# Kernel tuning notes

Hardware: AMD Instinct MI355X
Metric: run time of the kernel (lower is better)

## Reference

```python
import jax
import jax.numpy as jnp
from jax import lax
import numpy as np

D_MODEL = 1024
BATCH = 2
SEQ = 8192
DEPTH = 4

GRID_W = 64
CTX_LEN = 256
EPS = 1e-6

POOL_WIDTH = 512
POOL_WINDOWS = (2, 4, 8, 16)
POOL_GROUP = POOL_WIDTH // len(POOL_WINDOWS)

HY_WIDTH = 512
HY_EMB = 33
HY_BANDS = (HY_EMB - 1) // 2
HY_FILTER_HIDDEN = 64

MLA_HEADS = 8
QK_NOPE = 64
QK_ROPE = 32
QK_DIM = QK_NOPE + QK_ROPE
V_HEAD = 64
Q_LORA = 384
KV_LORA = 256
MLA_SCALE = QK_DIM ** -0.5
ROPE_BASE = 10000.0
Q_BLOCK = 128

D_FF = 4 * D_MODEL
N_BRANCH = 3
N_MOD = 6

OFF_POOL = 0
OFF_HY = OFF_POOL + POOL_WIDTH
OFF_Q = OFF_HY + 3 * HY_WIDTH
OFF_KV = OFF_Q + Q_LORA
OFF_GATE = OFF_KV + KV_LORA + QK_ROPE
D_IN = OFF_GATE + N_BRANCH * D_MODEL


def rmsnorm(x, g):
    xf = x.astype(jnp.float32)
    y = xf * lax.rsqrt(jnp.mean(xf * xf, axis=-1, keepdims=True) + EPS)
    return (y * g.astype(jnp.float32)).astype(x.dtype)


def axial_rope_tables(n_rows):
    f32 = jnp.float32
    rows = jnp.repeat(jnp.arange(n_rows, dtype=f32), GRID_W)
    cols = jnp.tile(jnp.arange(GRID_W, dtype=f32), n_rows)
    half = QK_ROPE // 2
    inv = ROPE_BASE ** (-jnp.arange(0, half, 2, dtype=f32) / half)
    ar = rows[:, None] * inv
    ac = cols[:, None] * inv
    ang = jnp.concatenate([ar, ar, ac, ac], axis=-1)
    return jnp.cos(ang), jnp.sin(ang)


def apply_axial_rope(x, cos, sin):
    q = QK_ROPE // 4
    rot = jnp.concatenate([-x[..., q:2 * q], x[..., :q], -x[..., 3 * q:], x[..., 2 * q:3 * q]], axis=-1)
    return x * cos.astype(x.dtype) + rot * sin.astype(x.dtype)


def pool_mixer(p, w_group, scale):
    f32 = jnp.float32
    b_, L, _ = p.shape
    pf = p.astype(f32)
    cs = jnp.concatenate([jnp.zeros((b_, 1, POOL_WIDTH), f32), jnp.cumsum(pf, axis=1)], axis=1)
    t = jnp.arange(L)
    outs = []
    for gi, w in enumerate(POOL_WINDOWS):
        lo = jnp.clip(t - w // 2, 0, L)
        hi = jnp.clip(t + w // 2, 0, L)
        sl = slice(gi * POOL_GROUP, (gi + 1) * POOL_GROUP)
        csg = cs[:, :, sl]
        mean = (jnp.take(csg, hi, axis=1) - jnp.take(csg, lo, axis=1)) / (hi - lo).astype(f32)[None, :, None]
        outs.append(mean - pf[:, :, sl])
    u = jnp.stack(outs, axis=2).astype(p.dtype)
    u = jnp.einsum('blgc,gcd->blgd', u, w_group).reshape(b_, L, POOL_WIDTH)
    return u * scale


def short_conv(u, w, b):
    up = jnp.pad(u, ((0, 0), (1, 1), (0, 0)))
    return up[:, :-2] * w[0] + up[:, 1:-1] * w[1] + up[:, 2:] * w[2] + b


def hyena_filter(L, w1, b1, freq1, w2, b2, freq2, w3, decay):
    f32 = jnp.float32
    t = jnp.linspace(0.0, 1.0, L, dtype=f32)[:, None]
    omega = 2.0 * np.pi * jnp.arange(L, dtype=f32)[:, None] / L
    bands = jnp.linspace(1e-4, HY_BANDS - 1, HY_BANDS, dtype=f32)[None, :]
    z = jnp.concatenate([t, jnp.cos(omega * bands), -jnp.sin(omega * bands)], axis=-1)
    hid = jnp.sin(freq1.astype(f32) * (z @ w1.astype(f32) + b1.astype(f32)))
    hid = jnp.sin(freq2.astype(f32) * (hid @ w2.astype(f32) + b2.astype(f32)))
    h = (hid @ w3.astype(f32)).reshape(L, 2, HY_WIDTH)
    h = h * jnp.exp(-t[:, :, None] * jnp.abs(decay.astype(f32)))
    h_fwd, h_bwd = h[:, 0], h[1:, 1]
    l1 = jnp.sum(jnp.abs(h_fwd), axis=0) + jnp.sum(jnp.abs(h_bwd), axis=0)
    filt = jnp.concatenate([h_fwd, jnp.zeros((1, HY_WIDTH), f32), h_bwd[::-1]], axis=0)
    return filt / l1


def long_conv(u, filt):
    L = u.shape[1]
    u_f = jnp.fft.rfft(u.astype(jnp.float32), n=2 * L, axis=1)
    f_f = jnp.fft.rfft(filt, n=2 * L, axis=0)
    y = jnp.fft.irfft(u_f * f_f[None], n=2 * L, axis=1)[:, :L]
    return y.astype(u.dtype)


def hyena_mixer(u, lp):
    L = u.shape[1]
    x0, x1, v = jnp.split(short_conv(u, lp['hy_conv_w'], lp['hy_conv_b']), 3, axis=-1)
    filt = hyena_filter(L, lp['hy_f_w1'], lp['hy_f_b1'], lp['hy_f_freq1'], lp['hy_f_w2'],
                        lp['hy_f_b2'], lp['hy_f_freq2'], lp['hy_f_w3'], lp['hy_decay'])
    zv = v * x1
    return x0 * (long_conv(zv, filt) + zv * lp['hy_bias'])


def mla_query(c_q, q_norm_g, w_uq, cos, sin):
    b_, L, _ = c_q.shape
    q = (rmsnorm(c_q, q_norm_g) @ w_uq).reshape(b_, L, MLA_HEADS, QK_DIM)
    if cos is None:
        return q
    q_pe = apply_axial_rope(q[..., QK_NOPE:], cos[None, :, None, :], sin[None, :, None, :])
    return jnp.concatenate([q[..., :QK_NOPE], q_pe], axis=-1)


def mla_kv(c_kv, kv_norm_g, w_ukv, cos, sin):
    b_, L, _ = c_kv.shape
    kv = (rmsnorm(c_kv[..., :KV_LORA], kv_norm_g) @ w_ukv).reshape(b_, L, MLA_HEADS, QK_NOPE + V_HEAD)
    k_nope, v = kv[..., :QK_NOPE], kv[..., QK_NOPE:]
    k_pe = c_kv[..., KV_LORA:]
    if cos is not None:
        k_pe = apply_axial_rope(k_pe, cos[None], sin[None])
    k_pe = jnp.broadcast_to(k_pe[:, :, None, :], (b_, L, MLA_HEADS, QK_ROPE))
    return jnp.concatenate([k_nope, k_pe], axis=-1), v


def attend(q, k, v):
    s = jnp.einsum('bqhd,bkhd->bhqk', q, k).astype(jnp.float32) * MLA_SCALE
    p = jax.nn.softmax(s, axis=-1).astype(v.dtype)
    return jnp.einsum('bhqk,bkhd->bqhd', p, v)


def blocked_attend(q, k, v):
    b_, L, H, dk = q.shape
    qb = q.reshape(b_, L // Q_BLOCK, Q_BLOCK, H, dk).transpose(1, 0, 2, 3, 4)
    ob = lax.map(lambda qi: attend(qi, k, v), qb)
    return ob.transpose(1, 0, 2, 3, 4).reshape(b_, L, H, V_HEAD)


def token_mix(proj, k_ctx, v_ctx, lp, cos, sin):
    b_, L, _ = proj.shape
    ga, gb, gc = jnp.split(jax.nn.sigmoid(proj[..., OFF_GATE:]), N_BRANCH, axis=-1)
    a = pool_mixer(proj[..., OFF_POOL:OFF_HY], lp['pool_w'], lp['pool_scale']) @ lp['pool_out']
    b = hyena_mixer(proj[..., OFF_HY:OFF_Q], lp) @ lp['hy_out']
    q = mla_query(proj[..., OFF_Q:OFF_KV], lp['q_norm_g'], lp['w_uq'], cos, sin)
    if cos is None:
        o = attend(q, k_ctx, v_ctx)
    else:
        k_lat, v_lat = mla_kv(proj[..., OFF_KV:OFF_GATE], lp['kv_norm_g'], lp['w_ukv'], cos, sin)
        o = blocked_attend(q, jnp.concatenate([k_ctx, k_lat], axis=1), jnp.concatenate([v_ctx, v_lat], axis=1))
    cm = o.reshape(b_, L, MLA_HEADS * V_HEAD) @ lp['w_o']
    return (ga * a + gb * b + gc * cm) @ lp['w_out']


def sq_relu_mlp(x, w1, w2):
    return jnp.square(jax.nn.relu(x @ w1)) @ w2


def setup_inputs(seed: int = 0) -> dict:
    key = jax.random.key(seed)
    ks = iter(jax.random.split(key, 40))
    f32 = jnp.float32

    def nrm(shape, s):
        return jax.random.normal(next(ks), shape, f32) * s

    def gain(shape):
        return 1.0 + nrm(shape, 0.02)

    L_ = DEPTH
    return {
        'x': nrm((BATCH, SEQ, D_MODEL), 1.0),
        'c': nrm((BATCH, D_MODEL), 1.0),
        'ctx': nrm((BATCH, CTX_LEN, D_MODEL), 1.0),
        'c_ctx': nrm((D_MODEL,), 1.0),
        'w_mod': nrm((L_, D_MODEL, N_MOD * D_MODEL), 0.5 * D_MODEL ** -0.5),
        'b_mod': nrm((L_, N_MOD * D_MODEL), 0.02),
        'norm1_g': gain((L_, D_MODEL)),
        'norm2_g': gain((L_, D_MODEL)),
        'w_in': nrm((L_, D_MODEL, D_IN), D_MODEL ** -0.5),
        'pool_w': nrm((L_, len(POOL_WINDOWS), POOL_GROUP, POOL_GROUP), POOL_GROUP ** -0.5),
        'pool_scale': 1.0 + nrm((L_, POOL_WIDTH), 0.1),
        'pool_out': nrm((L_, POOL_WIDTH, D_MODEL), POOL_WIDTH ** -0.5),
        'hy_conv_w': nrm((L_, 3, 3 * HY_WIDTH), 3 ** -0.5),
        'hy_conv_b': nrm((L_, 3 * HY_WIDTH), 0.02),
        'hy_f_w1': nrm((L_, HY_EMB, HY_FILTER_HIDDEN), HY_EMB ** -0.5),
        'hy_f_b1': nrm((L_, HY_FILTER_HIDDEN), 0.1),
        'hy_f_freq1': 1.0 + nrm((L_, HY_FILTER_HIDDEN), 0.1),
        'hy_f_w2': nrm((L_, HY_FILTER_HIDDEN, HY_FILTER_HIDDEN), HY_FILTER_HIDDEN ** -0.5),
        'hy_f_b2': nrm((L_, HY_FILTER_HIDDEN), 0.1),
        'hy_f_freq2': 1.0 + nrm((L_, HY_FILTER_HIDDEN), 0.1),
        'hy_f_w3': nrm((L_, HY_FILTER_HIDDEN, 2 * HY_WIDTH), HY_FILTER_HIDDEN ** -0.5),
        'hy_decay': jax.random.uniform(next(ks), (L_, 2, HY_WIDTH), f32, 3.0, 15.0),
        'hy_bias': nrm((L_, HY_WIDTH), 0.5),
        'hy_out': nrm((L_, HY_WIDTH, D_MODEL), HY_WIDTH ** -0.5),
        'q_norm_g': gain((L_, Q_LORA)),
        'w_uq': nrm((L_, Q_LORA, MLA_HEADS * QK_DIM), Q_LORA ** -0.5),
        'kv_norm_g': gain((L_, KV_LORA)),
        'w_ukv': nrm((L_, KV_LORA, MLA_HEADS * (QK_NOPE + V_HEAD)), KV_LORA ** -0.5),
        'w_o': nrm((L_, MLA_HEADS * V_HEAD, D_MODEL), (MLA_HEADS * V_HEAD) ** -0.5),
        'w_out': nrm((L_, D_MODEL, D_MODEL), D_MODEL ** -0.5),
        'w_ff1': nrm((L_, D_MODEL, D_FF), D_MODEL ** -0.5),
        'w_ff2': nrm((L_, D_FF, D_MODEL), D_FF ** -0.5),
        'final_g': gain((D_MODEL,)),
    }


def reference(x, c, ctx, c_ctx, w_mod, b_mod, norm1_g, norm2_g, w_in, pool_w, pool_scale, pool_out,
              hy_conv_w, hy_conv_b, hy_f_w1, hy_f_b1, hy_f_freq1, hy_f_w2, hy_f_b2, hy_f_freq2, hy_f_w3,
              hy_decay, hy_bias, hy_out, q_norm_g, w_uq, kv_norm_g, w_ukv, w_o, w_out, w_ff1, w_ff2,
              final_g):
    ROWS = x.shape[1] // GRID_W
    cos, sin = axial_rope_tables(ROWS)
    s_lat = jax.nn.silu(c)
    s_ctx = jax.nn.silu(c_ctx)
    h, hc = x, ctx
    for l in range(DEPTH):
        lp = {
            'pool_w': pool_w[l], 'pool_scale': pool_scale[l], 'pool_out': pool_out[l],
            'hy_conv_w': hy_conv_w[l], 'hy_conv_b': hy_conv_b[l],
            'hy_f_w1': hy_f_w1[l], 'hy_f_b1': hy_f_b1[l], 'hy_f_freq1': hy_f_freq1[l],
            'hy_f_w2': hy_f_w2[l], 'hy_f_b2': hy_f_b2[l], 'hy_f_freq2': hy_f_freq2[l],
            'hy_f_w3': hy_f_w3[l], 'hy_decay': hy_decay[l], 'hy_bias': hy_bias[l], 'hy_out': hy_out[l],
            'q_norm_g': q_norm_g[l], 'w_uq': w_uq[l], 'kv_norm_g': kv_norm_g[l], 'w_ukv': w_ukv[l],
            'w_o': w_o[l], 'w_out': w_out[l],
        }
        last = l == DEPTH - 1
        sh1, sc1, g1, sh2, sc2, g2 = jnp.split((s_lat @ w_mod[l] + b_mod[l])[:, None, :], N_MOD, axis=-1)
        mod_c = s_ctx @ w_mod[l] + b_mod[l]
        sh1c, sc1c = mod_c[:D_MODEL], mod_c[D_MODEL:2 * D_MODEL]
        xn = rmsnorm(h, norm1_g[l]) * (1 + sc1) + sh1
        xnc = rmsnorm(hc, norm1_g[l]) * (1 + sc1c) + sh1c
        if last:
            proj_c = None
            ckv_c = xnc @ w_in[l][:, OFF_KV:OFF_GATE]
# ... rest of the reference not shown
```

## Files before the change

### kernel.hip

```cpp
#include <hip/hip_runtime.h>
#include <hip/hip_cooperative_groups.h>
#include <cstdio>
namespace cg = cooperative_groups;

typedef unsigned short u16;
using bf16x8 = __attribute__((ext_vector_type(8))) short;
using f32x4 = __attribute__((ext_vector_type(4))) float;
using f32x16 = __attribute__((ext_vector_type(16))) float;

constexpr int D = 1024, SEQ = 8192, CTX = 256, SP = 8448, MROWS = 16896, NMT = 66;
constexpr int DIN = 5792, DINP = 5888, DFF = 4096;
constexpr int OFF_HY = 512, OFF_Q = 2048, OFF_KV = 2432, OFF_GATE = 2720;
constexpr int NT = 512;
constexpr float EPS = 1e-6f;

constexpr size_t WS_H = 0;
constexpr size_t WS_PROJ = WS_H + (size_t)MROWS * D * 4;
constexpr size_t WS_U = WS_PROJ + (size_t)MROWS * DINP * 2;
constexpr size_t WS_Y = WS_U + (size_t)MROWS * 512 * 2;
constexpr size_t WS_O = WS_Y + (size_t)MROWS * 512 * 2;
constexpr size_t WS_Q = WS_O + (size_t)MROWS * 512 * 2;
constexpr size_t WS_K = WS_Q + (size_t)16 * SP * 96 * 2;
constexpr size_t WS_VT = WS_K + (size_t)16 * SP * 96 * 2;
constexpr size_t WS_ZV = WS_VT + (size_t)16 * 64 * SP * 2;
// ... 332 lines not shown
    }
    GATE_LOAD(3);
#undef GATE_LOAD
#pragma unroll
    for (int m = 0; m < 4; ++m)
#pragma unroll
      for (int n = 0; n < 4; ++n)
#pragma unroll
        for (int j = 0; j < 4; ++j) {
          const unsigned w = gpk[m][n][j >> 1];
          const float gv = __uint_as_float((j & 1) ? (w & 0xffff0000u) : (w << 16));
          tot[m][n][j] += acc[m][n][j] / (1.f + __expf(-gv));
          acc[m][n][j] = 0.f;
        }
  }
  u16* mixb = (u16*)(p.ws + WS_ZV);
#pragma unroll
  for (int m = 0; m < 4; ++m)
#pragma unroll
    for (int n = 0; n < 4; ++n)
#pragma unroll
      for (int j = 0; j < 4; ++j)
        mixb[(size_t)(brow + wr * 64 + m * 16 + fq * 4 + j) * D + bcol + wc * 64 + n * 16 + fr] = f2bf(tot[m][n][j]);
#undef SA
#undef SB
#undef MIX_STAGE
}

__device__ __forceinline__ void tile_map(int t, int nM, int nN, int& pm, int& pn) {
  int nwg = nM * nN, wgid = t;
  {
    int q = nwg / 8, r = nwg % 8, xcd = wgid % 8, off = wgid / 8;
    wgid = (xcd < r ? xcd * (q + 1) : r * (q + 1) + (xcd - r) * q) + off;
  }
  int nig = 8 * nN, gid = wgid / nig, fm = gid * 8, gsz = min(nM - fm, 8);
  pm = fm + ((wgid % nig) % gsz);
  pn = (wgid % nig) / gsz;
}

__device__ __forceinline__ void p0_misc(const Ctx& p) {
  const int gtid = blockIdx.x * NT + tid_l(), gn = gridDim.x * NT;
  float4* h4 = (float4*)(p.ws + WS_H);
  const float4* x4 = (const float4*)pin(p, 0);
  const float4* c4 = (const float4*)pin(p, 2);
  for (int i = gtid; i < MROWS * 256; i += gn) {
    int m = i >> 8, q = i & 255, b = m / SP, pos = m - b * SP;
    float4 v = (pos < CTX) ? c4[(size_t)(b * CTX + pos) * 256 + q] : x4[(size_t)(b * SEQ + pos - CTX) * 256 + q];
    h4[i] = v;
  }
  float2* rope = (float2*)(p.ws + WS_ROPE);
  for (int i = gtid; i < 1024; i += gn) {
    int idx = i >> 3, f = i & 7;
    float inv = powf(10000.f, -(float)f / 8.f);
    float a = (float)idx * inv;
    rope[i] = make_float2(cosf(a), sinf(a));
  }
  {
    u16* w3t = (u16*)(p.ws + WS_W3T);
    const float* w3 = pin(p, 20);
    for (int i = gtid; i < 4 * 1024 * 64; i += gn) { int l = i >> 16, c2 = (i >> 6) & 1023, k = i & 63; w3t[i] = f2bf(w3[((size_t)l * 64 + k) * 1024 + c2]); }
  }
  float2* tw = (float2*)(p.ws + WS_TW);
  for (int i = gtid; i < 16384; i += gn) {
    float s, c;
    sincospif(-(float)i / 8192.f, &s, &c);
    tw[i] = make_float2(c, s);
  }
}

__device__ __forceinline__ void p0_mod_task(const Ctx& p, int task, char* smem) {
  float* s = (float*)smem;
  float* red = s + 3072;
  const int tid = tid_l();
  const int l = task / 48, chunk = task - l * 48;
  for (int i = tid; i < 3072; i += NT) {
    int g = i >> 10, k = i & 1023;
    float cv = (g < 2) ? pin(p, 1)[g * 1024 + k] : pin(p, 3)[k];
    s[i] = cv / (1.f + __expf(-cv));
  }
  __syncthreads();
  const int kq = tid >> 7, col = tid & 127, n = chunk * 128 + col;
  const float* W = pin(p, 4) + (size_t)l * 1024 * 6144 + n;
  float a0 = 0.f, a1 = 0.f, a2 = 0.f;
#pragma unroll 8
  for (int k = kq * 256; k < kq * 256 + 256; ++k) {
    float w = W[(size_t)k * 6144];
    a0 += s[k] * w; a1 += s[1024 + k] * w; a2 += s[2048 + k] * w;
  }
  red[(kq * 3 + 0) * 128 + col] = a0;
  red[(kq * 3 + 1) * 128 + col] = a1;
  red[(kq * 3 + 2) * 128 + col] = a2;
  __syncthreads();
  if (tid < 384) {
    int g = tid >> 7, c2 = tid & 127, n2 = chunk * 128 + c2;
    float v = red[(0 * 3 + g) * 128 + c2] + red[(1 * 3 + g) * 128 + c2] + red[(2 * 3 + g) * 128 + c2] + red[(3 * 3 + g) * 128 + c2];
    ((float*)(p.ws + WS_MOD))[(size_t)(l * 3 + g) * 6144 + n2] = v + pin(p, 5)[l * 6144 + n2];
  }
  __syncthreads();
}

__device__ __forceinline__ void p0_hid_task(const Ctx& p, int task, char* smem) {
  float* zs = (float*)smem;
  float* h1 = zs + 8 * 36;
  float* w1s = h1 + 8 * 64;
  float* w2s = w1s + 33 * 64;
  const int tid = tid_l(), tl = tid >> 6, j = tid & 63;
  const int l = task / 132, r = task - l * 132;
  const bool isctx = r >= 128;
  const int L = isctx ? 256 : 8192;
  const int tbase = (isctx ? (r - 128) : r) * 64;
  for (int i = tid; i < 33 * 64; i += NT) w1s[i] = pin(p, 14)[l * 33 * 64 + i];
  for (int i = tid; i < 64 * 64; i += NT) w2s[i] = pin(p, 17)[l * 64 * 64 + i];
  const float b1 = pin(p, 15)[l * 64 + j], f1 = pin(p, 16)[l * 64 + j], b2 = pin(p, 18)[l * 64 + j], f2 = pin(p, 19)[l * 64 + j];
  __syncthreads();
  for (int sub = 0; sub < 8; ++sub) {
    const int t = tbase + sub * 8 + tl;
    if (j < 33) {
      float z;
      if (j == 0) z = (float)t / (float)(L - 1);
      else {
        int i = (j - 1) & 15;
        float band = 1e-4f + (float)i * ((15.f - 1e-4f) / 15.f);
        float omega = 6.2831855f * (float)t / (float)L;
        float a = omega * band;
        z = (j <= 16) ? cosf(a) : -sinf(a);
      }
      zs[tl * 36 + j] = z;
    }
    __syncthreads();
    {
      float a = b1;
#pragma unroll
      for (int k = 0; k < 33; ++k) a += zs[tl * 36 + k] * w1s[k * 64 + j];
      h1[tl * 64 + j] = sinf(f1 * a);
    }
    __syncthreads();
    {
      float a = b2;
#pragma unroll 16
      for (int k = 0; k < 64; ++k) a += h1[tl * 64 + k] * w2s[k * 64 + j];
      float v = sinf(f2 * a);
      if (isctx) ((float*)(p.ws + WS_HID2C))[((size_t)l * 64 + j) * 256 + t] = v;
      else ((u16*)(p.ws + WS_HID2))[((size_t)l * 8192 + t) * 64 + j] = f2bf(v);
    }
  }
  __syncthreads();
}

__device__ __forceinline__ void wt_task(const float* __restrict__ W, int K, int N, u16* __restrict__ WT, int item, int nblkN, char* smem) {
  float* tile = (float*)smem;
  const int tid = tid_l();
  const int kb = item / nblkN, nb = item - kb * nblkN, k0 = kb * 64, n0 = nb * 64;
#pragma unroll
  for (int r = 0; r < 8; ++r) {
    int kk = r * 8 + (tid >> 6), nn = tid & 63;
    float v = (n0 + nn < N) ? W[(size_t)(k0 + kk) * N + n0 + nn] : 0.f;
    tile[kk * 65 + nn] = v;
  }
  __syncthreads();
  {
    int n = tid >> 3, kc = (tid & 7) * 8;
    uint4 o;
    o.x = pk2(tile[(kc + 0) * 65 + n], tile[(kc + 1) * 65 + n]);
    o.y = pk2(tile[(kc + 2) * 65 + n], tile[(kc + 3) * 65 + n]);
    o.z = pk2(tile[(kc + 4) * 65 + n], tile[(kc + 5) * 65 + n]);
    o.w = pk2(tile[(kc + 6) * 65 + n], tile[(kc + 7) * 65 + n]);
    *(uint4*)(WT + (size_t)(n0 + n) * K + k0 + kc) = o;
  }
  __syncthreads();
}

__device__ __forceinline__ void wpe_task(const Ctx& p, int l, int task, char* smem) {
  const int g = task >> 3, c0 = (task & 7) * 16, tid = tid_l();
  const float* pw = pin(p, 9) + ((size_t)(l * 4 + g) * 128) * 128;
  const float* sc = pin(p, 10) + l * 512 + g * 128;
  const float* po = pin(p, 11) + ((size_t)l * 512 + g * 128) * 1024;
  u16* WpeT = (u16*)(p.ws + WS_WPE) + (size_t)l * 1024 * 512;
  float* wl = (float*)smem;
  for (int i = tid; i < 16 * 128; i += NT) { int d = i & 127; wl[i] = pw[(c0 + (i >> 7)) * 128 + d] * sc[d]; }
  __syncthreads();
  float acc0[16], acc1[16];
#pragma unroll
  for (int i = 0; i < 16; ++i) { acc0[i] = 0.f; acc1[i] = 0.f; }
#pragma unroll 16
  for (int d = 0; d < 128; ++d) {
    float p0 = po[(size_t)d * 1024 + tid], p1 = po[(size_t)d * 1024 + 512 + tid];
#pragma unroll
    for (int i = 0; i < 16; ++i) { float w = wl[i * 128 + d]; acc0[i] += w * p0; acc1[i] += w * p1; }
  }
  uint4 o0, o1;
  o0.x = pk2(acc0[0], acc0[1]); o0.y = pk2(acc0[2], acc0[3]); o0.z = pk2(acc0[4], acc0[5]); o0.w = pk2(acc0[6], acc0[7]);
  o1.x = pk2(acc0[8], acc0[9]); o1.y = pk2(acc0[10], acc0[11]); o1.z = pk2(acc0[12], acc0[13]); o1.w = pk2(acc0[14], acc0[15]);
  uint4* dst = (uint4*)(WpeT + (size_t)tid * 512 + g * 128 + c0);
  dst[0] = o0; dst[1] = o1;
  o0.x = pk2(acc1[0], acc1[1]); o0.y = pk2(acc1[2], acc1[3]); o0.z = pk2(acc1[4], acc1[5]); o0.w = pk2(acc1[6], acc1[7]);
  o1.x = pk2(acc1[8], acc1[9]); o1.y = pk2(acc1[10], acc1[11]); o1.z = pk2(acc1[12], acc1[13]); o1.w = pk2(acc1[14], acc1[15]);
  dst = (uint4*)(WpeT + (size_t)(512 + tid) * 512 + g * 128 + c0);
  dst[0] = o0; dst[1] = o1;
  __syncthreads();
}

__device__ __forceinline__ void norm_rows(const Ctx& p, const float* gain, const float* modl, int sh_idx, int sc_idx, u16* outp) {
  const int tidx = tid_l(), lane = tidx & 63, gw = blockIdx.x * 8 + (tidx >> 6), ngw = gridDim.x * 8;
  const float* h = (const float*)(p.ws + WS_H);
  float4 g[4];
#pragma unroll
  for (int j = 0; j < 4; ++j) g[j] = *(const float4*)(gain + lane * 4 + 256 * j);
  for (int m0 = gw; m0 < MROWS; m0 += 2 * ngw) {
    const int m1 = m0 + ngw;
    const bool has1 = m1 < MROWS;
    const int m1c = has1 ? m1 : m0;
    const float4* hr0 = (const float4*)(h + (size_t)m0 * D) + lane;
    const float4* hr1 = (const float4*)(h + (size_t)m1c * D) + lane;
    float4 v0[4], v1[4];
#pragma unroll
    for (int j = 0; j < 4; ++j) { v0[j] = hr0[64 * j]; v1[j] = hr1[64 * j]; }
    const float* mg0 = modl + grp_of_row(m0) * 6144;
    const float* mg1 = modl + grp_of_row(m1c) * 6144;
    float s0 = 0.f, s1 = 0.f;
#pragma unroll
    for (int j = 0; j < 4; ++j) {
      s0 += v0[j].x * v0[j].x + v0[j].y * v0[j].y + v0[j].z * v0[j].z + v0[j].w * v0[j].w;
      s1 += v1[j].x * v1[j].x + v1[j].y * v1[j].y + v1[j].z * v1[j].z + v1[j].w * v1[j].w;
    }
    s0 = wave_sum(s0);
    s1 = wave_sum(s1);
    const float r0 = rsqrtf(s0 * (1.f / D) + EPS), r1 = rsqrtf(s1 * (1.f / D) + EPS);
    uint2* o0 = (uint2*)(outp + (size_t)m0 * D) + lane;
    uint2* o1 = (uint2*)(outp + (size_t)m1c * D) + lane;
#pragma unroll
    for (int j = 0; j < 4; ++j) {
      int n = lane * 4 + 256 * j;
      float4 sc = *(const float4*)(mg0 + sc_idx * 1024 + n), sh = *(const float4*)(mg0 + sh_idx * 1024 + n);
      uint2 o;
      o.x = pk2(v0[j].x * r0 * g[j].x * (1.f + sc.x) + sh.x, v0[j].y * r0 * g[j].y * (1.f + sc.y) + sh.y);
      o.y = pk2(v0[j].z * r0 * g[j].z * (1.f + sc.z) + sh.z, v0[j].w * r0 * g[j].w * (1.f + sc.w) + sh.w);
      o0[64 * j] = o;
    }
    if (has1) {
#pragma unroll
      for (int j = 0; j < 4; ++j) {
        int n = lane * 4 + 256 * j;
        float4 sc = *(const float4*)(mg1 + sc_idx * 1024 + n), sh = *(const float4*)(mg1 + sh_idx * 1024 + n);
        uint2 o;
        o.x = pk2(v1[j].x * r1 * g[j].x * (1.f + sc.x) + sh.x, v1[j].y * r1 * g[j].y * (1.f + sc.y) + sh.y);
        o.y = pk2(v1[j].z * r1 * g[j].z * (1.f + sc.z) + sh.z, v1[j].w * r1 * g[j].w * (1.f + sc.w) + sh.w);
        o1[64 * j] = o;
      }
    }
  }
}

// ... 241 lines not shown
      if (t >= 1) { X[16384 - t] = make_float2(hb, 0.f); l1 += fabsf(hf) + fabsf(hb); }
      else { X[8192] = make_float2(0.f, 0.f); l1 += fabsf(hf); }
    }
  }
  float l1tot = block_sum(l1, red);
  fft_dif(X, tw);
  float2 F[32];
  {
    float s = 1.f / (l1tot * 16384.f);
#pragma unroll
    for (int i = 0; i < 32; ++i) { float2 v = X[i * NT + tid]; F[i] = make_float2(v.x * s, v.y * s); }
  }
  __syncthreads();
#pragma unroll 8
  for (int i = 0; i < 16; ++i) {
    int t = i * NT + tid;
    X[t] = zp[CTX + t];
    X[8192 + t] = make_float2(0.f, 0.f);
  }
  __syncthreads();
  fft_dif(X, tw);
#pragma unroll
  for (int i = 0; i < 32; ++i) { int idx = i * NT + tid; X[idx] = cmul(X[idx], F[i]); }
  __syncthreads();
  fft_dit_inv(X, tw);
  {
    float2 zz[16];
#pragma unroll
    for (int i = 0; i < 16; ++i) zz[i] = zp[CTX + i * NT + tid];
#pragma unroll
    for (int i = 0; i < 16; ++i) {
      int t = i * NT + tid;
      float2 y = X[t];
      zp[CTX + t] = make_float2(y.x + bias * zz[i].x, y.y + bias * zz[i].y);
    }
  }
  __syncthreads();
  {
    float* hFc = (float*)smem;
    float* hBc = hFc + 256;
    float2* zc = (float2*)(hBc + 256);
    float l1c = 0.f;
    if (tid < 256) {
      int t = tid;
      const float* hc = (const float*)(p.ws + WS_HID2C) + (size_t)l * 64 * 256 + t;
      float hf = 0.f, hb = 0.f;
#pragma unroll 16
      for (int k = 0; k < 64; ++k) { float v = hc[k * 256]; hf += v * aux[k]; hb += v * aux[64 + k]; }
      float tl = (float)t * (1.f / 255.f);
      hf *= expf(-tl * dF);
      hb *= expf(-tl * dB);
      hFc[t] = hf;
      hBc[t] = hb;
      l1c = fabsf(hf) + (t >= 1 ? fabsf(hb) : 0.f);
      zc[t] = zp[t];
    }
    float l1ct = block_sum(l1c, red);
    const int bb = tid >> 8, t = tid & 255;
    float acc = 0.f;
    for (int s = 0; s < 256; ++s) {
      float kf = (s <= t) ? hFc[t - s] : hBc[s - t];
      float2 z = zc[s];
      acc += kf * (bb ? z.y : z.x);
    }
    float2 z = zc[t];
    ((float*)zp)[t * 2 + bb] = acc / l1ct + bias * (bb ? z.y : z.x);
    __syncthreads();
  }
}

constexpr int AT_KP = 208, AT_VP = 136, AT_STAGE = 64 * AT_KP + 64 * AT_VP;
__device__ __forceinline__ void attn_task(const Ctx& p, int bh, int qb, char* smem) {
  const int tid = tid_l(), wid = tid >> 6, lane = tid & 63, r = lane & 31, hh = lane >> 5;
  const u16* Qp = (const u16*)(p.ws + WS_Q) + ((size_t)bh * SP + qb * 256) * 96;
  const u16* Kp = (const u16*)(p.ws + WS_K) + (size_t)bh * SP * 96;
  const u16* Vp = (const u16*)(p.ws + WS_VT) + (size_t)bh * 64 * SP;
  const int nkt = (qb == 0) ? 4 : 132;
  bf16x8 qf[6];
#pragma unroll
  for (int ks = 0; ks < 6; ++ks) qf[ks] = *(const bf16x8*)(Qp + (size_t)(wid * 32 + r) * 96 + ks * 16 + hh * 8);
  f32x16 o0, o1;
#pragma unroll
  for (int i = 0; i < 16; ++i) { o0[i] = 0.f; o1[i] = 0.f; }
  float mrun = -1e30f, lrun = 0.f;
  const u16* src[3];
  int dst[3], kstep[3];
#pragma unroll
  for (int i = 0; i < 3; ++i) {
    int ch = tid + i * NT;
    if (ch < 768) { int row = ch / 12, cc = ch - row * 12; src[i] = Kp + (size_t)row * 96 + cc * 8; dst[i] = row * AT_KP + cc * 16; kstep[i] = 64 * 96; }
    else { int v = ch - 768, row = (v >> 3) & 63, cc = v & 7; src[i] = Vp + (size_t)row * SP + cc * 8; dst[i] = 64 * AT_KP + row * AT_VP + cc * 16; kstep[i] = 64; }
  }
  const bool has3 = tid < 256;
  uint4 st[3];
#define AT_LOAD(t)                                                                                   \
  do {                                                                                               \
    st[0] = *(const uint4*)(src[0] + (size_t)(t) * kstep[0]);                                        \
    st[1] = *(const uint4*)(src[1] + (size_t)(t) * kstep[1]);                                        \
    if (has3) st[2] = *(const uint4*)(src[2] + (size_t)(t) * kstep[2]);                              \
  } while (0)
#define AT_WRITE1(i, base)                                                                           \
  do {                                                                                               \
    uint2* d_ = (uint2*)((base) + dst[i]);                                                           \
    d_[0] = make_uint2(st[i].x, st[i].y);                                                            \
    d_[1] = make_uint2(st[i].z, st[i].w);                                                            \
  } while (0)
#define AT_WRITE(buf)                                                                                \
  do {                                                                                               \
    char* base_ = smem + (buf) * AT_STAGE;                                                           \
    AT_WRITE1(0, base_); AT_WRITE1(1, base_);                                                        \
    if (has3) AT_WRITE1(2, base_);                                                                   \
  } while (0)
  AT_LOAD(0);
  AT_WRITE(0);
  __syncthreads();
  for (int t = 0; t < nkt; ++t) {
    const int cur = t & 1;
    if (t + 1 < nkt) AT_LOAD(t + 1);
    const char* Ks = smem + cur * AT_STAGE;
    const char* Vs = Ks + 64 * AT_KP;
    f32x16 s0, s1;
#pragma unroll
    for (int i = 0; i < 16; ++i) { s0[i] = 0.f; s1[i] = 0.f; }
#pragma unroll
    for (int ks = 0; ks < 6; ++ks) {
      bf16x8 a0 = *(const bf16x8*)(Ks + r * AT_KP + ks * 32 + hh * 16);
      bf16x8 a1 = *(const bf16x8*)(Ks + (32 + r) * AT_KP + ks * 32 + hh * 16);
      s0 = __builtin_amdgcn_mfma_f32_32x32x16_bf16(a0, qf[ks], s0, 0, 0, 0);
      s1 = __builtin_amdgcn_mfma_f32_32x32x16_bf16(a1, qf[ks], s1, 0, 0, 0);
    }
    float mx = s0[0];
#pragma unroll
    for (int i = 1; i < 16; ++i) mx = fmaxf(mx, s0[i]);
#pragma unroll
    for (int i = 0; i < 16; ++i) mx = fmaxf(mx, s1[i]);
    mx = fmaxf(mx, shx(mx, 32));
    const float mnew = fmaxf(mrun, mx);
    const bool grow = __any(mnew > mrun);
    const float alpha = __builtin_amdgcn_exp2f(mrun - mnew);
    mrun = mnew;
    float ps = 0.f;
#pragma unroll
    for (int i = 0; i < 16; ++i) { s0[i] = __builtin_amdgcn_exp2f(s0[i] - mnew); ps += s0[i]; }
#pragma unroll
    for (int i = 0; i < 16; ++i) { s1[i] = __builtin_amdgcn_exp2f(s1[i] - mnew); ps += s1[i]; }
    lrun = lrun * alpha + ps;
    if (grow) {
#pragma unroll
      for (int i = 0; i < 16; ++i) { o0[i] *= alpha; o1[i] *= alpha; }
    }
#pragma unroll
    for (int kb = 0; kb < 2; ++kb) {
#pragma unroll
      for (int sI = 0; sI < 2; ++sI) {
        union { bf16x8 v; unsigned u[4]; } pu;
#pragma unroll
        for (int j = 0; j < 4; ++j) pu.u[j] = kb == 0 ? pk2(s0[8 * sI + 2 * j], s0[8 * sI + 2 * j + 1]) : pk2(s1[8 * sI + 2 * j], s1[8 * sI + 2 * j + 1]);
        const bf16x8 pf = pu.v;
        const int koff = (kb * 32 + 16 * sI + 4 * hh) * 2;
        union { bf16x8 v; uint2 h2[2]; } va, vb;
        va.h2[0] = *(const uint2*)(Vs + r * AT_VP + koff);
        va.h2[1] = *(const uint2*)(Vs + r * AT_VP + koff + 16);
        vb.h2[0] = *(const uint2*)(Vs + (32 + r) * AT_VP + koff);
        vb.h2[1] = *(const uint2*)(Vs + (32 + r) * AT_VP + koff + 16);
        o0 = __builtin_amdgcn_mfma_f32_32x32x16_bf16(va.v, pf, o0, 0, 0, 0);
        o1 = __builtin_amdgcn_mfma_f32_32x32x16_bf16(vb.v, pf, o1, 0, 0, 0);
      }
    }
    if (t + 1 < nkt) AT_WRITE(cur ^ 1);
    __syncthreads();
  }
  const float ltot = lrun + shx(lrun, 32);
  const float inv = 1.f / ltot;
  const int b = bh >> 3, head = bh & 7;
  u16* Op = (u16*)(p.ws + WS_O) + ((size_t)b * SP + qb * 256 + wid * 32 + r) * 512 + head * 64;
#pragma unroll
  for (int g = 0; g < 4; ++g) {
    uint2 w0, w1;
    w0.x = pk2(o0[4 * g] * inv, o0[4 * g + 1] * inv);
    w0.y = pk2(o0[4 * g + 2] * inv, o0[4 * g + 3] * inv);
    w1.x = pk2(o1[4 * g] * inv, o1[4 * g + 1] * inv);
    w1.y = pk2(o1[4 * g + 2] * inv, o1[4 * g + 3] * inv);
    *(uint2*)(Op + 8 * g + 4 * hh) = w0;
    *(uint2*)(Op + 32 + 8 * g + 4 * hh) = w1;
  }
#undef AT_LOAD
#undef AT_WRITE
#undef AT_WRITE1
}

__device__ __forceinline__ void hypost_task(const Ctx& p, int task, char* smem) {
  const int tid = tid_l(), lane = tid & 63, wid = tid >> 6;
  const int tile64 = task >> 1, ch0 = (task & 1) * 256;
  const int m0 = tile64 * 64, b = m0 / SP, pos0 = m0 - b * SP;
  float* T = (float*)smem;
  const float* ZV = (const float*)(p.ws + WS_ZV);
#pragma unroll 8
  for (int cc = 0; cc < 32; ++cc) {
    int c = wid * 32 + cc;
    T[c * 65 + lane] = ZV[((size_t)(ch0 + c) * SP + pos0 + lane) * 2 + b];
  }
  __syncthreads();
  u16* Y = (u16*)(p.ws + WS_Y);
  const int c = tid & 255, th = tid >> 8;
  u16* yp = Y + (size_t)(m0 + th * 32) * 512 + ch0 + c;
  u16 yv[32];
#pragma unroll
  for (int i = 0; i < 32; ++i) yv[i] = yp[(size_t)i * 512];
#pragma unroll
  for (int i = 0; i < 32; ++i) yp[(size_t)i * 512] = f2bf(bf2f(yv[i]) * T[c * 65 + th * 32 + i]);
  __syncthreads();
}

#ifndef PHMASK
#define PHMASK 0xFFFF
#endif
#define PHON(k) (((PHMASK) >> (k)) & 1)
constexpr int NPH = 1 + 4 * 10 + 1;
__global__ void __launch_bounds__(NT, 2) mega(Params prm) {
  __shared__ __attribute__((aligned(1024))) char smem[LDS_BYTES];
  cg::grid_group grid = cg::this_grid();
  const int bid = blockIdx.x, nb = gridDim.x;
  {
    unsigned long long* it = (unsigned long long*)(smem + AUX_OFF + 6144);
    if (threadIdx.x < 33) it[threadIdx.x] = (unsigned long long)prm.in[threadIdx.x];
    __syncthreads();
  }
  if (prm.ph_lo == 0) {
    Ctx p;
    p.intab = (const unsigned long long*)(smem + AUX_OFF + 6144);
    p.ws = prm.ws;
    p.out = prm.out;
    const int bid = blockIdx.x, nb = gridDim.x;
      if (PHON(10)) {
      p0_misc(p);
      for (int t = bid; t < 192; t += nb) p0_mod_task(p, t, smem);
      for (int t = bid; t < 528; t += nb) p0_hid_task(p, t, smem);
      for (int t = bid; t < 128; t += nb) { const int w = (t + 64) & 127; wpe_task(p, w >> 5, w & 31, smem); }
      }
  }
  unsigned nbar = 0;
  for (int ph = prm.ph_lo; ph < prm.ph_hi; ++ph) {
    Ctx p;
    p.intab = (const unsigned long long*)(smem + AUX_OFF + 6144);
    p.ws = prm.ws;
    p.out = prm.out;
    asm volatile("" : "+s"(p.ws), "+s"(p.out));
    float* modall = (float*)(p.ws + WS_MOD);
    u16* proj = (u16*)(p.ws + WS_PROJ);
    u16* xn = (u16*)(p.ws + WS_U);
    char* wo = (char*)p.out;
    if (ph == 0) {
    } else if (ph == NPH - 1) {
      if (PHON(11)) final_norm(p);
    } else {
      const int l = (ph - 1) / 10, sp = (ph - 1) % 10;
      const float* modl = modall + (size_t)l * 3 * 6144;
      GD* tab = (GD*)(smem + AUX_OFF + 4096);
      int ng = 0, nN0 = 0, nN1 = 0, nsplit = 1;
      bool seq = false;
      const float* gate = modl;
      if (sp == 0 && PHON(0)) {
        for (int t = bid; t < 4168; t += nb) {
          int r = t;
          if (r < 1472) { wt_task(pin(p, 8) + (size_t)l * 1024 * DIN, 1024, DIN, (u16*)(wo + WO_IN), r, 92, smem); continue; } r -= 1472;
          if (r < 1024) { wt_task(pin(p, 30) + (size_t)l * 1024 * 4096, 1024, 4096, (u16*)(wo + WO_FF1), r, 64, smem); continue; } r -= 1024;
          if (r < 1024) { wt_task(pin(p, 31) + (size_t)l * 4096 * 1024, 4096, 1024, (u16*)(wo + WO_FF2), r, 16, smem); continue; } r -= 1024;
          if (r < 256) { wt_task(pin(p, 29) + (size_t)l * 1024 * 1024, 1024, 1024, (u16*)(wo + WO_OUT), r, 16, smem); continue; } r -= 256;
          if (r < 128) { wt_task(pin(p, 23) + (size_t)l * 512 * 1024, 512, 1024, (u16*)(wo + WO_HY), r, 16, smem); continue; } r -= 128;
          if (r < 128) { wt_task(pin(p, 28) + (size_t)l * 512 * 1024, 512, 1024, (u16*)(wo + WO_WO), r, 16, smem); continue; } r -= 128;
          if (r < 72) { wt_task(pin(p, 25) + (size_t)l * 384 * 768, 384, 768, (u16*)(wo + WO_UQ), r, 12, smem); continue; } r -= 72;
          wt_task(pin(p, 27) + (size_t)l * 256 * 1024, 256, 1024, (u16*)(wo + WO_UKV), r, 16, smem);
        }
        norm_rows(p, pin(p, 6) + l * 1024, modl, 0, 1, xn);
      } else if (sp == 1 && PHON(1)) {
        if (threadIdx.x == 0) tab[0] = GD{xn, 1024, (const u16*)(wo + WO_IN), 1024, 1024, 23, EM_PROJ, 1};
        ng = 1; nN0 = 23;
      } else if (sp == 2 && PHON(2)) {
        for (int t = bid; t < 264 * 6; t += nb) premix_task(p, l, t, smem);
        {
          Epi ef{EM_FILT, p.ws, gate, nullptr, (u16*)(wo + WO_FILT)};
          const u16* hA = (const u16*)(p.ws + WS_HID2) + (size_t)l * 8192 * 64;
          const u16* wB = (const u16*)(p.ws + WS_W3T) + (size_t)l * 1024 * 64;
#pragma unroll 1
          for (int t = nb - 1 - bid; t < 128; t += nb) gemm_tile(hA, 64, wB, 64, 64, (t >> 2) * 256, (t & 3) * 256, smem, ef);
        }
      } else if (sp == 3 && PHON(3)) {
        for (int t = bid; t < 512; t += nb) fft_task(p, l, t, smem);
        if (threadIdx.x == 0) {
          tab[0] = GD{proj + OFF_Q, DINP, (const u16*)(wo + WO_UQ), 384, 384, 3, EM_Q, 1};
          tab[1] = GD{proj + OFF_KV, DINP, (const u16*)(wo + WO_UKV), 256, 256, 4, EM_KV, 1};
        }
        ng = 2; nN0 = 3; nN1 = 4;
        for (int i = tid_l(); i < 1024; i += NT) ((float2*)(smem + 131072))[i] = ((const float2*)(p.ws + WS_ROPE))[i];
      } else if (sp == 4 && PHON(4)) {
        for (int t = bid; t < 528; t += nb) {
          int bh, qb;
          if (t < 512) { int rnd = t >> 8, w = t & 255; bh = (w & 7) + 8 * rnd; qb = 1 + (w >> 3); }
          else { bh = t - 512; qb = 0; }
          attn_task(p, bh, qb, smem);
        }
        for (int t = bid; t < 528; t += nb) hypost_task(p, t, smem);
      } else if (sp == 5 && PHON(5)) {
        for (int t = bid; t < 8 * 68; t += nb) {
          const int x = t & 7, g = t >> 3, pm = (g >> 2) * 8 + x;
          if (pm < 132) mix_tile(p, l, pm, g & 3, smem);
        }
      } else if (sp == 6 && PHON(6)) {
        if (threadIdx.x == 0) tab[0] = GD{(const u16*)(p.ws + WS_ZV), 1024, (const u16*)(wo + WO_OUT), 1024, 1024, 4, EM_RESID, 4};
        ng = 1; nN0 = 4; nsplit = 4;
        gate = modl + 2 * 1024;
      } else if (sp == 7 && PHON(7)) {
        norm_rows(p, pin(p, 7) + l * 1024, modl, 3, 4, xn);
      } else if (sp == 8 && PHON(8)) {
        if (threadIdx.x == 0) tab[0] = GD{xn, 1024, (const u16*)(wo + WO_FF1), 1024, 1024, 16, EM_SQRELU, 1};
        ng = 1; nN0 = 16;
      } else if (sp == 9 && PHON(9)) {
        if (threadIdx.x == 0) tab[0] = GD{proj, DFF, (const u16*)(wo + WO_FF2), 4096, 4096, 4, EM_RESID, 8};
        ng = 1; nN0 = 4; nsplit = 8;
        gate = modl + 5 * 1024;
      }
      if (ng > 0) {
        __syncthreads();
        const int nt0 = (nsplit > 1) ? (64 * nN0 + 2 * nN0 * nsplit) : NMT * nN0, ntot = seq ? nt0 : nt0 + NMT * nN1;
        const int nseq = seq ? ng : 1;
        const int nitems = ((ntot - bid + nb - 1) / nb) * nseq;
#pragma unroll 1
        for (int it = 0; it < nitems; ++it) {
          int t = bid + (it / nseq) * nb, gi = it % nseq, tt = t;
          if (!seq && t >= nt0) { gi = 1; tt = t - nt0; }
          const volatile GD* gp = tab + gi;
          unsigned long long a64 = (unsigned long long)gp->A, b64 = (unsigned long long)gp->Bt;
          a64 = ((unsigned long long)(unsigned)__builtin_amdgcn_readfirstlane((unsigned)(a64 >> 32)) << 32) | (unsigned long long)(unsigned)__builtin_amdgcn_readfirstlane((unsigned)a64);
          b64 = ((unsigned long long)(unsigned)__builtin_amdgcn_readfirstlane((unsigned)(b64 >> 32)) << 32) | (unsigned long long)(unsigned)__builtin_amdgcn_readfirstlane((unsigned)b64);
          const int lda = __builtin_amdgcn_readfirstlane(gp->lda), ldb = __builtin_amdgcn_readfirstlane(gp->ldb);
          const int K = __builtin_amdgcn_readfirstlane(gp->K), nN = __builtin_amdgcn_readfirstlane(gp->nN);
          const int ks = __builtin_amdgcn_readfirstlane(gp->ks);
          const int mode = __builtin_amdgcn_readfirstlane(gp->mode);
          int pm, pn, Kuse = K, emode = mode;
          if (ks > 1) {
            const int nlat = 64 * nN;
            if (tt < nlat) { int pm64; tile_map(tt, 64, nN, pm64, pn); pm = (pm64 >> 5) * 33 + 1 + (pm64 & 31); }
            else {
              int u = tt - nlat, kp = u % ks, tile = u / ks;
              pm = (tile / nN) * 33; pn = tile % nN;
              Kuse = K / ks; emode = EM_RESID_AT;
              a64 += (unsigned long long)kp * Kuse * 2; b64 += (unsigned long long)kp * Kuse * 2;
            }
          } else tile_map(tt, NMT, nN, pm, pn);
          Epi e{emode, p.ws, gate, (const float2*)(smem + 131072), nullptr};
          gemm_tile((const u16*)a64, lda, (const u16*)b64, ldb, Kuse, pm * 256, pn * 256, smem, e);
        }
      }
    }
    if (ph + 1 < prm.ph_hi) {
      if (ph == prm.ph_lo) grid.sync();
// ... 35 lines not shown
```

Measured before the change: 8.127 ms.

## Prefetch weight-transpose tiles, add lazy softmax rescaling, unroll modulation GEMV further

The weight transpose/convert loop becomes a persistent per-block loop that decodes and loads the next 64x64 tile into registers while the current tile is written through LDS and stored. This overlaps global-load latency with the transpose work. Attention's online softmax now starts the running max at zero and folds the negated max into the MFMA accumulator init. It rescales the output and sum only when a row's new scores exceed the current offset by more than 8, which removes most per-tile max/alpha work. The cost is some numeric risk: exponentials can reach 2^8, and rows whose scores are all very negative could underflow. The modulation GEMV loop unroll also rises from 8 to 32.

```diff
diff --git a/kernel.hip b/kernel.hip
--- a/kernel.hip
+++ b/kernel.hip
@@ -438,7 +438,7 @@
   const int kq = tid >> 7, col = tid & 127, n = chunk * 128 + col;
   const float* W = pin(p, 4) + (size_t)l * 1024 * 6144 + n;
   float a0 = 0.f, a1 = 0.f, a2 = 0.f;
-#pragma unroll 8
+#pragma unroll 32
   for (int k = kq * 256; k < kq * 256 + 256; ++k) {
     float w = W[(size_t)k * 6144];
     a0 += s[k] * w; a1 += s[1024 + k] * w; a2 += s[2048 + k] * w;
@@ -503,27 +503,65 @@
   __syncthreads();
 }
 
-__device__ __forceinline__ void wt_task(const float* __restrict__ W, int K, int N, u16* __restrict__ WT, int item, int nblkN, char* smem) {
+struct WtItem { const float* W; u16* WT; int K, N, k0, n0; };
+__device__ __forceinline__ WtItem wt_decode(const Ctx& p, int l, int r) {
+  char* wo = (char*)p.out;
+  WtItem it;
+  int nblk;
+  if (r < 1472) { it.W = pin(p, 8) + (size_t)l * 1024 * DIN; it.K = 1024; it.N = DIN; it.WT = (u16*)(wo + WO_IN); nblk = 92; }
+  else if ((r -= 1472) < 1024) { it.W = pin(p, 30) + (size_t)l * 1024 * 4096; it.K = 1024; it.N = 4096; it.WT = (u16*)(wo + WO_FF1); nblk = 64; }
+  else if ((r -= 1024) < 1024) { it.W = pin(p, 31) + (size_t)l * 4096 * 1024; it.K = 4096; it.N = 1024; it.WT = (u16*)(wo + WO_FF2); nblk = 16; }
+  else if ((r -= 1024) < 256) { it.W = pin(p, 29) + (size_t)l * 1024 * 1024; it.K = 1024; it.N = 1024; it.WT = (u16*)(wo + WO_OUT); nblk = 16; }
+  else if ((r -= 256) < 128) { it.W = pin(p, 23) + (size_t)l * 512 * 1024; it.K = 512; it.N = 1024; it.WT = (u16*)(wo + WO_HY); nblk = 16; }
+  else if ((r -= 128) < 128) { it.W = pin(p, 28) + (size_t)l * 512 * 1024; it.K = 512; it.N = 1024; it.WT = (u16*)(wo + WO_WO); nblk = 16; }
+  else if ((r -= 128) < 72) { it.W = pin(p, 25) + (size_t)l * 384 * 768; it.K = 384; it.N = 768; it.WT = (u16*)(wo + WO_UQ); nblk = 12; }
+  else { r -= 72; it.W = pin(p, 27) + (size_t)l * 256 * 1024; it.K = 256; it.N = 1024; it.WT = (u16*)(wo + WO_UKV); nblk = 16; }
+  const int kb = r / nblk, nb2 = r - kb * nblk;
+  it.k0 = kb * 64; it.n0 = nb2 * 64;
+  return it;
+}
+__device__ __forceinline__ void wt_load(const WtItem& it, int tid, float (&v)[8]) {
+  const int nn = tid & 63, kq = tid >> 6;
+  const bool ok = it.n0 + nn < it.N;
+  const float* src = it.W + (size_t)(it.k0 + kq) * it.N + it.n0 + (ok ? nn : 0);
+#pragma unroll
+  for (int r = 0; r < 8; ++r) { float x = src[(size_t)(r * 8) * it.N]; v[r] = ok ? x : 0.f; }
+}
+__device__ __forceinline__ void wt_phase(const Ctx& p, int l, char* smem) {
   float* tile = (float*)smem;
   const int tid = tid_l();
-  const int kb = item / nblkN, nb = item - kb * nblkN, k0 = kb * 64, n0 = nb * 64;
-#pragma unroll
-  for (int r = 0; r < 8; ++r) {
-    int kk = r * 8 + (tid >> 6), nn = tid & 63;
-    float v = (n0 + nn < N) ? W[(size_t)(k0 + kk) * N + n0 + nn] : 0.f;
-    tile[kk * 65 + nn] = v;
-  }
-  __syncthreads();
-  {
-    int n = tid >> 3, kc = (tid & 7) * 8;
-    uint4 o;
-    o.x = pk2(tile[(kc + 0) * 65 + n], tile[(kc + 1) * 65 + n]);
-    o.y = pk2(tile[(kc + 2) * 65 + n], tile[(kc + 3) * 65 + n]);
-    o.z = pk2(tile[(kc + 4) * 65 + n], tile[(kc + 5) * 65 + n]);
-    o.w = pk2(tile[(kc + 6) * 65 + n], tile[(kc + 7) * 65 + n]);
-    *(uint4*)(WT + (size_t)(n0 + n) * K + k0 + kc) = o;
-  }
-  __syncthreads();
+  const int bid = blockIdx.x, nb = gridDim.x;
+  int t = bid;
+  if (t >= 4168) return;
+  WtItem cur = wt_decode(p, l, t);
+  float v[8];
+  wt_load(cur, tid, v);
+#pragma unroll 1
+  while (true) {
+    const int tn = t + nb;
+    const bool more = tn < 4168;
+    WtItem nxt = cur;
+    float vn[8];
+    if (more) { nxt = wt_decode(p, l, tn); wt_load(nxt, tid, vn); }
+#pragma unroll
+    for (int r = 0; r < 8; ++r) tile[(r * 8 + (tid >> 6)) * 65 + (tid & 63)] = v[r];
+    __syncthreads();
+    {
+      int n = tid >> 3, kc = (tid & 7) * 8;
+      uint4 o;
+      o.x = pk2(tile[(kc + 0) * 65 + n], tile[(kc + 1) * 65 + n]);
+      o.y = pk2(tile[(kc + 2) * 65 + n], tile[(kc + 3) * 65 + n]);
+      o.z = pk2(tile[(kc + 4) * 65 + n], tile[(kc + 5) * 65 + n]);
+      o.w = pk2(tile[(kc + 6) * 65 + n], tile[(kc + 7) * 65 + n]);
+      *(uint4*)(cur.WT + (size_t)(cur.n0 + n) * cur.K + cur.k0 + kc) = o;
+    }
+    __syncthreads();
+    if (!more) break;
+    cur = nxt;
+#pragma unroll
+    for (int r = 0; r < 8; ++r) v[r] = vn[r];
+    t = tn;
+  }
 }
 
 __device__ __forceinline__ void wpe_task(const Ctx& p, int l, int task, char* smem) {
@@ -931,7 +969,7 @@
   f32x16 o0, o1;
 #pragma unroll
   for (int i = 0; i < 16; ++i) { o0[i] = 0.f; o1[i] = 0.f; }
-  float mrun = -1e30f, lrun = 0.f;
+  float mrun = 0.f, lrun = 0.f;
   const u16* src[3];
   int dst[3], kstep[3];
 #pragma unroll
@@ -969,8 +1007,11 @@
     const char* Ks = smem + cur * AT_STAGE;
     const char* Vs = Ks + 64 * AT_KP;
     f32x16 s0, s1;
-#pragma unroll
-    for (int i = 0; i < 16; ++i) { s0[i] = 0.f; s1[i] = 0.f; }
+    {
+      const float nm = -mrun;
+#pragma unroll
+      for (int i = 0; i < 16; ++i) { s0[i] = nm; s1[i] = nm; }
+    }
 #pragma unroll
     for (int ks = 0; ks < 6; ++ks) {
       bf16x8 a0 = *(const bf16x8*)(Ks + r * AT_KP + ks * 32 + hh * 16);
@@ -978,26 +1019,22 @@
       s0 = __builtin_amdgcn_mfma_f32_32x32x16_bf16(a0, qf[ks], s0, 0, 0, 0);
       s1 = __builtin_amdgcn_mfma_f32_32x32x16_bf16(a1, qf[ks], s1, 0, 0, 0);
     }
-    float mx = s0[0];
-#pragma unroll
-    for (int i = 1; i < 16; ++i) mx = fmaxf(mx, s0[i]);
-#pragma unroll
-    for (int i = 0; i < 16; ++i) mx = fmaxf(mx, s1[i]);
+    float mx = fmaxf(s0[0], s1[0]);
+#pragma unroll
+    for (int i = 1; i < 16; ++i) mx = fmaxf(mx, fmaxf(s0[i], s1[i]));
     mx = fmaxf(mx, shx(mx, 32));
-    const float mnew = fmaxf(mrun, mx);
-    const bool grow = __any(mnew > mrun);
-    const float alpha = __builtin_amdgcn_exp2f(mrun - mnew);
-    mrun = mnew;
+    if (__any(mx > 8.f)) {
+      const float delta = mx > 8.f ? mx : 0.f;
+      const float alpha = __builtin_amdgcn_exp2f(-delta);
+      mrun += delta;
+      lrun *= alpha;
+#pragma unroll
+      for (int i = 0; i < 16; ++i) { s0[i] -= delta; s1[i] -= delta; o0[i] *= alpha; o1[i] *= alpha; }
+    }
     float ps = 0.f;
 #pragma unroll
-    for (int i = 0; i < 16; ++i) { s0[i] = __builtin_amdgcn_exp2f(s0[i] - mnew); ps += s0[i]; }
-#pragma unroll
-    for (int i = 0; i < 16; ++i) { s1[i] = __builtin_amdgcn_exp2f(s1[i] - mnew); ps += s1[i]; }
-    lrun = lrun * alpha + ps;
-    if (grow) {
-#pragma unroll
-      for (int i = 0; i < 16; ++i) { o0[i] *= alpha; o1[i] *= alpha; }
-    }
+    for (int i = 0; i < 16; ++i) { s0[i] = __builtin_amdgcn_exp2f(s0[i]); s1[i] = __builtin_amdgcn_exp2f(s1[i]); ps += s0[i] + s1[i]; }
+    lrun += ps;
 #pragma unroll
     for (int kb = 0; kb < 2; ++kb) {
 #pragma unroll
@@ -1110,17 +1147,7 @@
       bool seq = false;
       const float* gate = modl;
       if (sp == 0 && PHON(0)) {
-        for (int t = bid; t < 4168; t += nb) {
-          int r = t;
-          if (r < 1472) { wt_task(pin(p, 8) + (size_t)l * 1024 * DIN, 1024, DIN, (u16*)(wo + WO_IN), r, 92, smem); continue; } r -= 1472;
-          if (r < 1024) { wt_task(pin(p, 30) + (size_t)l * 1024 * 4096, 1024, 4096, (u16*)(wo + WO_FF1), r, 64, smem); continue; } r -= 1024;
-          if (r < 1024) { wt_task(pin(p, 31) + (size_t)l * 4096 * 1024, 4096, 1024, (u16*)(wo + WO_FF2), r, 16, smem); continue; } r -= 1024;
-          if (r < 256) { wt_task(pin(p, 29) + (size_t)l * 1024 * 1024, 1024, 1024, (u16*)(wo + WO_OUT), r, 16, smem); continue; } r -= 256;
-          if (r < 128) { wt_task(pin(p, 23) + (size_t)l * 512 * 1024, 512, 1024, (u16*)(wo + WO_HY), r, 16, smem); continue; } r -= 128;
-          if (r < 128) { wt_task(pin(p, 28) + (size_t)l * 512 * 1024, 512, 1024, (u16*)(wo + WO_WO), r, 16, smem); continue; } r -= 128;
-          if (r < 72) { wt_task(pin(p, 25) + (size_t)l * 384 * 768, 384, 768, (u16*)(wo + WO_UQ), r, 12, smem); continue; } r -= 72;
-          wt_task(pin(p, 27) + (size_t)l * 256 * 1024, 256, 1024, (u16*)(wo + WO_UKV), r, 16, smem);
-        }
+        wt_phase(p, l, smem);
         norm_rows(p, pin(p, 6) + l * 1024, modl, 0, 1, xn);
       } else if (sp == 1 && PHON(1)) {
         if (threadIdx.x == 0) tab[0] = GD{xn, 1024, (const u16*)(wo + WO_IN), 1024, 1024, 23, EM_PROJ, 1};
```

Measured after the change: 7.948 ms. 2.2% less time.
